# Performance work log

Measured on AMD Instinct MI355X. Metric: run time of the kernel, lower is better.

## Reference

```python
import math
import jax
import jax.numpy as jnp
from jax import lax

D_MODEL = 1024
BATCH = 8
SEQ = 2048
DEPTH = 2

N_BRANCH = 4
MIX_W = D_MODEL // 2
RMS_EPS = 1e-6
HG_DK = 128
HG_HEADS = MIX_W // HG_DK
HG_DV = MIX_W // HG_HEADS
HG_CHUNK = 64
HG_TINY = 1e-30
RW_HEAD = 64
RW_HEADS = MIX_W // RW_HEAD
RW_DECAY_LORA = 64
RW_A_LORA = 64
RW_V_LORA = 32
RW_G_LORA = 128
RW_LN_EPS = 64e-5
S5_GROUP = 16
S5_GROUPS = MIX_W // S5_GROUP
S5_STATE = 64
MB_HEADDIM = 64
MB_HEADS = MIX_W // MB_HEADDIM
MB_GROUPS = 2
MB_STATE = 128
MB_CONV = 4
MB_CHUNK = 128
FF_HIDDEN = -(-8 * D_MODEL // (3 * 256)) * 256
GATE_COLS = N_BRANCH * D_MODEL
HG_COLS = 4 * MIX_W
RW_COLS = 3 * MIX_W + RW_DECAY_LORA + RW_A_LORA + RW_G_LORA
S5_COLS = MIX_W
MB_XBC = MIX_W + 2 * MB_GROUPS * MB_STATE
MB_COLS = MIX_W + MB_XBC + MB_HEADS
IN_COLS = GATE_COLS + HG_COLS + RW_COLS + S5_COLS + MB_COLS


def rmsnorm(x, w):
    xf = x.astype(jnp.float32)
    y = xf * lax.rsqrt(jnp.mean(xf * xf, axis=-1, keepdims=True) + RMS_EPS)
    return (y * w.astype(jnp.float32)).astype(x.dtype)


def causal_shift(z):
    return jnp.pad(z, ((0, 0), (1, 0), (0, 0)))[:, :-1]


def segsum_exp(a):
    T = a.shape[-1]
    rep = jnp.broadcast_to(a[..., :, None], a.shape + (T,))
    strict = jnp.tril(jnp.ones((T, T), dtype=bool), -1)
    cs = jnp.cumsum(jnp.where(strict, rep, 0.0), axis=-2)
    return jnp.where(jnp.tril(jnp.ones((T, T), dtype=bool)), jnp.exp(cs), 0.0)


def hgrn2_mixer(z, lower_bound, norm_w):
    bsz, seq, _ = z.shape
    nc = seq // HG_CHUNK
    q, f, i, g = jnp.split(z.astype(jnp.float32), 4, axis=-1)
    lb = lower_bound.astype(jnp.float32)
    q = jax.nn.silu(q)
    log_f = jnp.log(jnp.maximum(lb + (1.0 - lb) * jax.nn.sigmoid(f), HG_TINY))
    k = (1.0 - lb) * jax.nn.sigmoid(-f)

    def to_chunks(t):
        return t.reshape(bsz, nc, HG_CHUNK, HG_HEADS, -1).transpose(1, 0, 3, 2, 4)

    causal = jnp.tril(jnp.ones((HG_CHUNK, HG_CHUNK), dtype=bool))[None, None, :, :, None]

    def chunk_step(state, inp):
        qc, kc, vc, lfc = inp
        b = jnp.cumsum(lfc, axis=2)
        diff = b[:, :, :, None, :] - b[:, :, None, :, :]
        decay = jnp.where(causal, jnp.exp(jnp.where(causal, diff, 0.0)), 0.0)
        att = jnp.sum(qc[:, :, :, None, :] * kc[:, :, None, :, :] * decay, axis=-1)
        o = jnp.einsum('bhts,bhsv->bhtv', att, vc) + jnp.einsum('bhtk,bhkv->bhtv', qc * jnp.exp(b), state)
        b_last = b[:, :, -1:, :]
        state = (jnp.exp(b_last[:, :, 0, :])[..., None] * state
                 + jnp.einsum('bhsk,bhsv->bhkv', kc * jnp.exp(b_last - b), vc))
        return state, o

    state0 = jnp.zeros((bsz, HG_HEADS, HG_DK, HG_DV), jnp.float32)
    _, o = lax.scan(chunk_step, state0, (to_chunks(q), to_chunks(k), to_chunks(i), to_chunks(log_f)))
    o = o.transpose(1, 0, 3, 2, 4).reshape(bsz, seq, HG_HEADS, HG_DV)
    o = rmsnorm(o, norm_w.reshape(HG_HEADS, HG_DV)).reshape(bsz, seq, MIX_W)
    return (o * jax.nn.silu(g)).astype(z.dtype)


def rwkv7_recurrence(r, w, k, v, a, b):
    bsz, _, h, n = r.shape

    def step(state, inp):
        r_t, w_t, k_t, v_t, a_t, b_t = inp
        sa = jnp.einsum('bhvk,bhk->bhv', state, a_t)
        state = (state * w_t[:, :, None, :] + sa[..., None] * b_t[:, :, None, :]
                 + v_t[..., None] * k_t[:, :, None, :])
        return state, jnp.einsum('bhvk,bhk->bhv', state, r_t)

    xs = (jnp.moveaxis(r, 1, 0), jnp.moveaxis(w, 1, 0), jnp.moveaxis(k, 1, 0),
          jnp.moveaxis(v, 1, 0), jnp.moveaxis(a, 1, 0), jnp.moveaxis(b, 1, 0))
    _, y = lax.scan(step, jnp.zeros((bsz, h, n, n), jnp.float32), xs)
    return jnp.moveaxis(y, 0, 1)


def rwkv7_mixer(z, v_first, vres, mu, w0, w2, a0, a2, g2, k_k, k_a, r_k, ln_w, ln_b):
    bsz, seq, _ = z.shape
    zf = z.astype(jnp.float32)
    zs = zf + (causal_shift(zf) - zf) * mu
    r, k, v, xw, xa, xg = jnp.split(
        zs, [MIX_W, 2 * MIX_W, 3 * MIX_W, 3 * MIX_W + RW_DECAY_LORA,
             3 * MIX_W + RW_DECAY_LORA + RW_A_LORA], axis=-1)
    w_log = -jax.nn.softplus(-(w0 + jnp.tanh(xw) @ w2)) - 0.5
    decay = jnp.exp(-jnp.exp(w_log))
    if vres is None:
        v_first = v
    else:
        v0, v1, v2 = vres
        v = v + (v_first - v) * jax.nn.sigmoid(v0 + (v @ v1) @ v2)
    a = jax.nn.sigmoid(a0 + xa @ a2)
    g = jax.nn.sigmoid(xg) @ g2

    def heads(t):
        return t.reshape(bsz, seq, RW_HEADS, RW_HEAD)

    kk = heads(k * k_k)
    kk = kk / jnp.maximum(jnp.sqrt(jnp.sum(kk * kk, axis=-1, keepdims=True)), 1e-12)
    k = heads(k * (1.0 + (a - 1.0) * k_a))
    r, vh, ah = heads(r), heads(v), heads(a)
    y = rwkv7_recurrence(r, heads(decay), k, vh, -kk, kk * ah)
    mean = jnp.mean(y, axis=-1, keepdims=True)
    var = jnp.mean(jnp.square(y - mean), axis=-1, keepdims=True)
    y = ((y - mean) * lax.rsqrt(var + RW_LN_EPS) * ln_w.reshape(RW_HEADS, RW_HEAD)
         + ln_b.reshape(RW_HEADS, RW_HEAD))
    y = y + jnp.sum(r * k * r_k, axis=-1, keepdims=True) * vh
    y = y.reshape(bsz, seq, MIX_W) * g
    return y.astype(z.dtype), v_first


def complex_affine_combine(e1, e2):
    a1r, a1i, b1r, b1i = e1
    a2r, a2i, b2r, b2i = e2
    return (a2r * a1r - a2i * a1i, a2r * a1i + a2i * a1r,
            a2r * b1r - a2i * b1i + b2r, a2r * b1i + a2i * b1r + b2i)


def s5_mixer(z, a_re, a_im, b_re, b_im, c_re, c_im, d_skip, log_dt, w_glu, b_glu):
    bsz, seq, _ = z.shape
    u = z.astype(jnp.float32)
    ug = u.reshape(bsz, seq, S5_GROUPS, S5_GROUP)
    dt = jnp.exp(log_dt)[:, None]
    mag = jnp.exp(dt * a_re)
    lam_re, lam_im = mag * jnp.cos(dt * a_im), mag * jnp.sin(dt * a_im)
    den = a_re * a_re + a_im * a_im
    coef_re = ((lam_re - 1.0) * a_re + lam_im * a_im) / den
    coef_im = (lam_im * a_re - (lam_re - 1.0) * a_im) / den
    bb_re = coef_re[..., None] * b_re - coef_im[..., None] * b_im
    bb_im = coef_re[..., None] * b_im + coef_im[..., None] * b_re
    bu_re = jnp.einsum('bsgc,gnc->bsgn', ug, bb_re)
    bu_im = jnp.einsum('bsgc,gnc->bsgn', ug, bb_im)
    elems = (jnp.broadcast_to(lam_re, bu_re.shape), jnp.broadcast_to(lam_im, bu_re.shape), bu_re, bu_im)
    _, _, h_re, h_im = lax.associative_scan(complex_affine_combine, elems, axis=1)
    y = jnp.einsum('bsgn,gcn->bsgc', h_re, c_re) - jnp.einsum('bsgn,gcn->bsgc', h_im, c_im)
    y = y.reshape(bsz, seq, MIX_W) + d_skip * u
    y = jax.nn.gelu(y)
    y = y * jax.nn.sigmoid(y @ w_glu + b_glu)
    return y.astype(z.dtype)


def ssd_chunked(x, a, b, c):
    bsz, seq, h, p = x.shape
    nc = seq // MB_CHUNK
    x = x.reshape(bsz, nc, MB_CHUNK, h, p)
    b = b.reshape(bsz, nc, MB_CHUNK, h, -1)
    c = c.reshape(bsz, nc, MB_CHUNK, h, -1)
    a = a.reshape(bsz, nc, MB_CHUNK, h).transpose(0, 3, 1, 2)
    a_cum = jnp.cumsum(a, axis=-1)
    scores = jnp.einsum('bclhn,bcshn->bhcls', c, b) * segsum_exp(a)
    y_diag = jnp.einsum('bhcls,bcshp->bclhp', scores, x)
    decay_states = jnp.exp(a_cum[..., -1:] - a_cum)
    states = jnp.einsum('bclhn,bhcl,bclhp->bchpn', b, decay_states, x)
    states = jnp.concatenate([jnp.zeros_like(states[:, :1]), states], axis=1)
    decay_chunk = segsum_exp(jnp.pad(a_cum[..., -1], ((0, 0), (0, 0), (1, 0))))
    states = jnp.einsum('bhzc,bchpn->bzhpn', decay_chunk, states)[:, :-1]
    y_off = jnp.einsum('bclhn,bchpn,bhcl->bclhp', c, states, jnp.exp(a_cum))
    return (y_diag + y_off).reshape(bsz, seq, h, p)


def mamba2_mixer(z, conv_w, conv_b, dt_bias, a_log, d_skip, norm_w):
    bsz, seq, _ = z.shape
    zf = z.astype(jnp.float32)
    gate, xbc, dt_raw = jnp.split(zf, [MIX_W, MIX_W + MB_XBC], axis=-1)
    xp = jnp.pad(xbc, ((0, 0), (MB_CONV - 1, 0), (0, 0)))
    conv = conv_b
    for j in range(MB_CONV):
        conv = conv + xp[:, j:j + seq] * conv_w[j]
    xbc = jax.nn.silu(conv)
    xs, bm, cm = jnp.split(xbc, [MIX_W, MIX_W + MB_GROUPS * MB_STATE], axis=-1)
    rep = MB_HEADS // MB_GROUPS
    bm = jnp.repeat(bm.reshape(bsz, seq, MB_GROUPS, MB_STATE), rep, axis=2)
    cm = jnp.repeat(cm.reshape(bsz, seq, MB_GROUPS, MB_STATE), rep, axis=2)
    xs = xs.reshape(bsz, seq, MB_HEADS, MB_HEADDIM)
    dt = jax.nn.softplus(dt_raw + dt_bias)
    a = -jnp.exp(a_log.astype(jnp.float32))
    y = ssd_chunked(xs * dt[..., None], a * dt, bm, cm) + d_skip[:, None] * xs
    y = rmsnorm(y.reshape(bsz, seq, MIX_W) * jax.nn.silu(gate), norm_w)
    return y.astype(z.dtype)


def swiglu(h, w_in, w_out):
    gate, up = jnp.split(h @ w_in, 2, axis=-1)
    return (jax.nn.silu(gate) * up) @ w_out


def setup_inputs(seed: int = 0) -> dict:
    key = jax.random.key(seed)
    keys = jax.random.split(key, 48)
    counter = [0]

    def nk():
        counter[0] += 1
        return keys[counter[0] - 1]

    def nrm(shape, scale):
        return scale * jax.random.normal(nk(), shape, jnp.float32)

    def unif(shape, lo, hi):
        return jax.random.uniform(nk(), shape, jnp.float32, lo, hi)

    L = DEPTH
    Lv = DEPTH - 1
# ... rest of the reference not shown
```

## Files before the change

### kernel.hip

```cpp
#include <hip/hip_runtime.h>
#include <hip/hip_cooperative_groups.h>
#include <cstdio>
#include <cstdint>
namespace cg = cooperative_groups;

#ifndef COOP
#define COOP 1
#endif

typedef unsigned short bf16_t;
typedef __attribute__((ext_vector_type(8))) short bf16x8;
typedef __attribute__((ext_vector_type(4))) float f32x4;
typedef __attribute__((ext_vector_type(4))) unsigned u32x4;

constexpr int T_TOK = 16384, SEQ = 2048, DM = 1024;
constexpr int IN_COLS = 9992, NZ = 5896, ZS = 5904;
constexpr int ZHG = 0, ZRW = 2048, ZS5 = 3840, ZMB = 4352;
constexpr int FFH = 2816;
constexpr int NPH_LAYER = 10, NPHASES = 21;

constexpr size_t OFF_WTIN   = 0;
constexpr size_t OFF_WTGATE = OFF_WTIN + (size_t)5896 * 1024 * 2;
constexpr size_t OFF_WTBR   = OFF_WTGATE + (size_t)4096 * 1024 * 2;
constexpr size_t OFF_WTOUT  = OFF_WTBR + (size_t)4 * 1024 * 512 * 2;
constexpr size_t OFF_WTF1   = OFF_WTOUT + (size_t)1024 * 1024 * 2;
constexpr size_t OFF_WTF2   = OFF_WTF1 + (size_t)5632 * 1024 * 2;
constexpr size_t OFF_WTGLU  = OFF_WTF2 + (size_t)1024 * 2816 * 2;
constexpr size_t OFF_U      = OFF_WTGLU + (size_t)512 * 512 * 2;
constexpr size_t OFF_Z      = OFF_U + (size_t)T_TOK * 1024 * 2;
constexpr size_t OFF_VF     = OFF_Z + (size_t)T_TOK * ZS * 2;
constexpr size_t OFF_BAR    = OFF_VF + (size_t)T_TOK * 512 * 2;
constexpr size_t OFF_WTGATE_B = OFF_BAR + 16384;
constexpr size_t OFF_WB_B     = OFF_WTGATE_B + (size_t)4096 * 1024 * 2;
constexpr size_t WS_NEED      = OFF_WB_B + (OFF_U - OFF_WTBR);
constexpr size_t DELTA_GATE   = OFF_WTGATE_B - OFF_WTGATE;
constexpr size_t DELTA_WB     = OFF_WB_B - OFF_WTBR;
#define WOFF_GATE(l) (OFF_WTGATE + (size_t)(l) * DELTA_GATE)
#define WOFF(off, l) ((off) + (size_t)(l) * DELTA_WB)

struct Params {
  const float* in[41];
  float* out;
  char* ws;
};

enum { I_X = 0, I_NORM_MIX, I_W_IN, I_W_BRANCH, I_W_OUT, I_NORM_FFN, I_W_FFN_IN, I_W_FFN_OUT, I_NORM_FINAL,
       I_HG_LB, I_HG_NW, I_RW_MU, I_RW_W0, I_RW_W2, I_RW_A0, I_RW_A2, I_RW_G2, I_RW_KK, I_RW_KA, I_RW_RK,
       I_RW_LNW, I_RW_LNB, I_RW_V0, I_RW_V1, I_RW_V2, I_S5_ARE, I_S5_AIM, I_S5_BRE, I_S5_BIM, I_S5_CRE,
       I_S5_CIM, I_S5_D, I_S5_LOGDT, I_S5_WGLU, I_S5_BGLU, I_MB_CONVW, I_MB_CONVB, I_MB_DTB, I_MB_ALOG,
       I_MB_D, I_MB_NW };

__device__ __forceinline__ float bf2f(bf16_t v) { return __uint_as_float(((unsigned)v) << 16); }
typedef __attribute__((ext_vector_type(2))) __bf16 bf16x2_t;
__device__ __forceinline__ unsigned pack2(float a, float b) {
  bf16x2_t v;
  v[0] = (__bf16)a;
  v[1] = (__bf16)b;
  return __builtin_bit_cast(unsigned, v);
}
__device__ __forceinline__ bf16_t f2bf(float f) { return (bf16_t)(pack2(f, 0.f) & 0xffffu); }
__device__ __forceinline__ float sigmoidf_(float x) { return 1.f / (1.f + __expf(-x)); }
__device__ __forceinline__ float siluf_(float x) { return x / (1.f + __expf(-x)); }
__device__ __forceinline__ float softplusf_(float x) { return x > 20.f ? x : log1pf(__expf(x)); }
__device__ __forceinline__ float gelu_tanh(float x) {
  float u = 0.7978845608028654f * (x + 0.044715f * x * x * x);
  return 0.5f * x * (1.f + tanhf(u));
}
__device__ __forceinline__ float quad_sum(float x) {
  x += __builtin_bit_cast(float, __builtin_amdgcn_update_dpp(0, __builtin_bit_cast(int, x), 0xB1, 0xF, 0xF, true));
  x += __builtin_bit_cast(float, __builtin_amdgcn_update_dpp(0, __builtin_bit_cast(int, x), 0x4E, 0xF, 0xF, true));
  return x;
}
__device__ __forceinline__ float oct_sum(float x) {
  x = quad_sum(x);
  x += __builtin_bit_cast(float, __builtin_amdgcn_update_dpp(0, __builtin_bit_cast(int, x), 0x141, 0xF, 0xF, true));
  return x;
}
__device__ __forceinline__ float sum16(float x) {
  x += __shfl_xor(x, 1); x += __shfl_xor(x, 2); x += __shfl_xor(x, 4); x += __shfl_xor(x, 8);
  return x;
}
__device__ __forceinline__ float sum64(float x) {
  x = sum16(x); x += __shfl_xor(x, 16); x += __shfl_xor(x, 32);
  return x;
}

__device__ __forceinline__ int opaque_tid() {
  int t = threadIdx.x;
  asm volatile("" : "+v"(t));
  return t;
// ... 56 lines not shown
    *reinterpret_cast<u32x4*>(ad_ + 12288) = P##a3;                            \
    *reinterpret_cast<u32x4*>(bd_) = P##b0;                                    \
    *reinterpret_cast<u32x4*>(bd_ + 4096) = P##b1;                             \
    if (WIDE) {                                                                \
      *reinterpret_cast<u32x4*>(bd_ + 8192) = P##b2;                           \
      *reinterpret_cast<u32x4*>(bd_ + 12288) = P##b3;                          \
    }                                                                          \
  }
#define COMPUTE(BUF)                                                           \
  {                                                                            \
    const char* a_s = smem + (BUF) * 16384;                                    \
    const char* b_s = smem + 32768 + (BUF) * (BN * 128);                       \
    _Pragma("unroll") for (int ks = 0; ks < 2; ++ks) {                         \
      bf16x8 af[4], bfr[BN / 32];                                              \
      _Pragma("unroll") for (int mi = 0; mi < 4; ++mi)                         \
          af[mi] = *reinterpret_cast<const bf16x8*>(a_s + (aoff[mi] ^ (ks * 64)));       \
      _Pragma("unroll") for (int ni = 0; ni < BN / 32; ++ni)                   \
          bfr[ni] = *reinterpret_cast<const bf16x8*>(b_s + (boff[ni] ^ (ks * 64)));      \
      _Pragma("unroll") for (int mi = 0; mi < 4; ++mi)                         \
        _Pragma("unroll") for (int ni = 0; ni < BN / 32; ++ni)                 \
          acc[mi][ni] = __builtin_amdgcn_mfma_f32_16x16x32_bf16(bfr[ni], af[mi], acc[mi][ni], 0, 0, 0); \
    }                                                                          \
  }
  if constexpr (WIDE) {
    GLOAD(R, 0);
    SSTORE(R, 0);
    GLOAD(R, 1);
    if (nk > 2) GLOAD(Q, 2);
    __syncthreads();
#pragma unroll 1
    for (int kt = 0; kt < nk; kt += 2) {
      __builtin_amdgcn_sched_barrier(0);
      COMPUTE(0);
      __builtin_amdgcn_sched_barrier(0);
      SSTORE(R, 1);
      if (kt + 3 < nk) GLOAD(R, kt + 3);
      __syncthreads();
      __builtin_amdgcn_sched_barrier(0);
      COMPUTE(1);
      __builtin_amdgcn_sched_barrier(0);
      if (kt + 2 < nk) SSTORE(Q, 0);
      if (kt + 4 < nk) GLOAD(Q, kt + 4);
      __syncthreads();
    }
  } else {
    GLOAD(R, 0);
    SSTORE(R, 0);
// ... 3 lines not shown
      const int buf = kt & 1;
      const bool more = (kt + 1 < nk);
      if (more) GLOAD(R, kt + 1);
      __builtin_amdgcn_sched_barrier(0);
      COMPUTE(buf);
      __builtin_amdgcn_sched_barrier(0);
      if (more) SSTORE(R, buf ^ 1);
      __syncthreads();
    }
  }
#undef GLOAD
#undef SSTORE
#undef COMPUTE
}

template <int BN>
__device__ __forceinline__ void zero_acc(f32x4 (&acc)[4][BN / 32]) {
#pragma unroll
  for (int mi = 0; mi < 4; ++mi)
#pragma unroll
    for (int ni = 0; ni < BN / 32; ++ni) acc[mi][ni] = f32x4{0.f, 0.f, 0.f, 0.f};
}

__device__ __forceinline__ void gemm_mainloop_big(f32x4 (&acc)[8][4], const bf16_t* A, int lda, int m0, const bf16_t* Bt,
                                                  int ldb, int n0, int nmax, int K, char* smem, const int tid) {
  const int lane = tid & 63, wid = tid >> 6, wm = wid >> 1, wn = wid & 1;
  const int q = tid & 3, r0 = tid >> 2;
  unsigned offA[4], offB[2];
#pragma unroll
  for (int i = 0; i < 4; ++i) offA[i] = ((unsigned)(m0 + r0 + 64 * i) * (unsigned)lda + (unsigned)q * 8u) * 2u;
#pragma unroll
  for (int i = 0; i < 2; ++i) {
    int row = n0 + r0 + 64 * i;
    row = row < nmax ? row : nmax;
    offB[i] = ((unsigned)row * (unsigned)ldb + (unsigned)q * 8u) * 2u;
  }
  const unsigned sto = (unsigned)r0 * 64u + (unsigned)((q ^ ((r0 >> 2) & 3)) << 4);
  unsigned aoff[8], boff[4];
#pragma unroll
  for (int mi = 0; mi < 8; ++mi) {
    int row = wm * 128 + mi * 16 + (lane & 15);
    aoff[mi] = (unsigned)row * 64u + (unsigned)(((lane >> 4) ^ ((row >> 2) & 3)) << 4);
  }
#pragma unroll
  for (int ni = 0; ni < 4; ++ni) {
    int row = wn * 64 + ni * 16 + (lane & 15);
    boff[ni] = (unsigned)row * 64u + (unsigned)(((lane >> 4) ^ ((row >> 2) & 3)) << 4);
  }
  const char* Ab = reinterpret_cast<const char*>(A);
  const char* Bb = reinterpret_cast<const char*>(Bt);
  const int nk = K >> 5;
  u32x4 Ra0, Ra1, Ra2, Ra3, Rb0, Rb1;
#define BG_LOAD(TILE)                                                  \
  {                                                                    \
    const char* Ak_ = Ab + (size_t)(TILE) * 64;                        \
    const char* Bk_ = Bb + (size_t)(TILE) * 64;                        \
    Ra0 = *reinterpret_cast<const u32x4*>(Ak_ + offA[0]);              \
    Ra1 = *reinterpret_cast<const u32x4*>(Ak_ + offA[1]);              \
    Ra2 = *reinterpret_cast<const u32x4*>(Ak_ + offA[2]);              \
    Ra3 = *reinterpret_cast<const u32x4*>(Ak_ + offA[3]);              \
    Rb0 = *reinterpret_cast<const u32x4*>(Bk_ + offB[0]);              \
    Rb1 = *reinterpret_cast<const u32x4*>(Bk_ + offB[1]);              \
  }
#define BG_STORE(BUF)                                                  \
  {                                                                    \
    char* ad_ = smem + (BUF) * 16384 + sto;                            \
    char* bd_ = smem + 32768 + (BUF) * 8192 + sto;                     \
    *reinterpret_cast<u32x4*>(ad_) = Ra0;                              \
    *reinterpret_cast<u32x4*>(ad_ + 4096) = Ra1;                       \
    *reinterpret_cast<u32x4*>(ad_ + 8192) = Ra2;                       \
    *reinterpret_cast<u32x4*>(ad_ + 12288) = Ra3;                      \
    *reinterpret_cast<u32x4*>(bd_) = Rb0;                              \
    *reinterpret_cast<u32x4*>(bd_ + 4096) = Rb1;                       \
  }
  BG_LOAD(0);
  BG_STORE(0);
  __syncthreads();
#pragma unroll 1
  for (int kt = 0; kt < nk; ++kt) {
    const int buf = kt & 1;
    const bool more = (kt + 1 < nk);
    if (more) BG_LOAD(kt + 1);
    __builtin_amdgcn_sched_barrier(0);
    {
      const char* a_s = smem + buf * 16384;
      const char* b_s = smem + 32768 + buf * 8192;
      bf16x8 bfr[4], af[8];
#pragma unroll
      for (int ni = 0; ni < 4; ++ni) bfr[ni] = *reinterpret_cast<const bf16x8*>(b_s + boff[ni]);
#pragma unroll
      for (int mi = 0; mi < 8; ++mi) af[mi] = *reinterpret_cast<const bf16x8*>(a_s + aoff[mi]);
      __builtin_amdgcn_sched_barrier(0);
#pragma unroll
      for (int mi = 0; mi < 8; ++mi)
#pragma unroll
        for (int ni = 0; ni < 4; ++ni)
          acc[mi][ni] = __builtin_amdgcn_mfma_f32_16x16x32_bf16(bfr[ni], af[mi], acc[mi][ni], 0, 0, 0);
    }
    __builtin_amdgcn_sched_barrier(0);
    if (more) BG_STORE(buf ^ 1);
    __syncthreads();
  }
#undef BG_LOAD
#undef BG_STORE
}

__device__ __forceinline__ void zero_acc_big(f32x4 (&acc)[8][4]) {
#pragma unroll
  for (int mi = 0; mi < 8; ++mi)
#pragma unroll
    for (int ni = 0; ni < 4; ++ni) acc[mi][ni] = f32x4{0.f, 0.f, 0.f, 0.f};
}

__device__ __forceinline__ void conv_tile(const float* src, int ld, int nlimit, int k0, int n0, bf16_t* dst, int Kd, int mode,
                                          char* smem, const int tid) {
  float* sT = reinterpret_cast<float*>(smem);
#pragma unroll
  for (int i = 0; i < 16; ++i) {
    int kk = i * 4 + (tid >> 6), nn = tid & 63;
    float v = (n0 + nn < nlimit) ? src[(size_t)(k0 + kk) * ld + n0 + nn] : 0.f;
    sT[kk * 65 + nn] = v;
  }
  __syncthreads();
  {
    int nn = tid >> 2, kq = tid & 3;
    int n = n0 + nn;
    if (n < nlimit) {
// ... 57 lines not shown
    int nt = c >> 4, kt = c & 15;
    conv_tile(p.in[I_W_OUT] + (size_t)l * 1024 * 1024, 1024, 1024, kt * 64, nt * 64, (bf16_t*)(ws + WOFF(OFF_WTOUT, l)), 1024, 0, smem, tid);
    return;
  }
  c -= CT_OUT;
  if (c < CT_F1) {
    int nt = c >> 4, kt = c & 15;
    conv_tile(p.in[I_W_FFN_IN] + (size_t)l * 1024 * 5632, 5632, 5632, kt * 64, nt * 64, (bf16_t*)(ws + WOFF(OFF_WTF1, l)), 1024, 1, smem, tid);
    return;
  }
  c -= CT_F1;
  if (c < CT_F2) {
    int nt = c / 44, kt = c % 44;
    conv_tile(p.in[I_W_FFN_OUT] + (size_t)l * FFH * 1024, 1024, 1024, kt * 64, nt * 64, (bf16_t*)(ws + WOFF(OFF_WTF2, l)), FFH, 0, smem, tid);
    return;
  }
  c -= CT_F2;
  {
    int nt = c >> 3, kt = c & 7;
    conv_tile(p.in[I_S5_WGLU] + (size_t)l * 512 * 512, 512, 512, kt * 64, nt * 64, (bf16_t*)(ws + WOFF(OFF_WTGLU, l)), 512, 0, smem, tid);
  }
}

__device__ void phase_convert_norm(const Params& p, int l, char* smem) {
  const int tid = opaque_tid();
  const int nconv = (l == 0) ? CT_TOTAL : 0;
  const int ntask = nconv + T_TOK / 4;
  const float* xsrc = (l == 0) ? p.in[I_X] : p.out;
  for (int t = blockIdx.x; t < ntask; t += gridDim.x) {
    if (t < nconv) {
      convert_one(p, l, t, smem, tid);
    } else {
      int row = (t - nconv) * 4 + (tid >> 6);
      rmsnorm_row_to_bf16(xsrc + (size_t)row * DM, p.in[I_NORM_MIX] + l * DM, (bf16_t*)(p.ws + OFF_U) + (size_t)row * DM, tid & 63);
    }
  }
}

__device__ void phase_norm_only(const Params& p, const float* xsrc, const float* w) {
  const int tid = opaque_tid();
  for (int t = blockIdx.x; t < T_TOK / 4; t += gridDim.x) {
    int row = t * 4 + (tid >> 6);
    rmsnorm_row_to_bf16(xsrc + (size_t)row * DM, w, (bf16_t*)(p.ws + OFF_U) + (size_t)row * DM, tid & 63);
  }
}

__device__ __forceinline__ bool tile_map(int t, int NT, int& mt, int& nt) {
  const int x = t & 7, r = t >> 3;
  const int cnt = (NT + 7) >> 3;
  const int ni = r % cnt;
  mt = r / cnt;
  nt = x + 8 * ni;
  return nt < NT;
}
// ... 38 lines not shown
    const float4* x4 = reinterpret_cast<const float4*>(sIn + j * 16);
#pragma unroll
    for (int q = 0; q < 4; ++q) {
      float4 x = x4[q];
      a0[q * 4 + 0] = fmaf(w0, x.x, a0[q * 4 + 0]); a1[q * 4 + 0] = fmaf(w1, x.x, a1[q * 4 + 0]);
      a0[q * 4 + 1] = fmaf(w0, x.y, a0[q * 4 + 1]); a1[q * 4 + 1] = fmaf(w1, x.y, a1[q * 4 + 1]);
      a0[q * 4 + 2] = fmaf(w0, x.z, a0[q * 4 + 2]); a1[q * 4 + 2] = fmaf(w1, x.z, a1[q * 4 + 2]);
      a0[q * 4 + 3] = fmaf(w0, x.w, a0[q * 4 + 3]); a1[q * 4 + 3] = fmaf(w1, x.w, a1[q * 4 + 3]);
    }
  }
}

__device__ __forceinline__ float rw_shift(const bf16_t* Z, int row, int s, int rc, float mu) {
  float cur = bf2f(Z[(size_t)row * ZS + ZRW + rc]);
  float prev = (s > 0) ? bf2f(Z[(size_t)(row - 1) * ZS + ZRW + rc]) : 0.f;
  return cur + (prev - cur) * mu;
}

__device__ void phase_rwprep(const Params& p, int l, char* smem) {
  const bf16_t* Z = (const bf16_t*)(p.ws + OFF_Z);
  bf16_t* LW = (bf16_t*)(p.ws + OFF_U);
  bf16_t* LA = LW + (size_t)T_TOK * 512;
  bf16_t* VF = (bf16_t*)(p.ws + OFF_VF);
  float* sXw = reinterpret_cast<float*>(smem);
  float* sXa = sXw + 64 * 16;
  float* sTmp = sXa + 64 * 16;
  float* sZv = sTmp + 32 * 16;
  const float* mu = p.in[I_RW_MU] + l * 1792;
  const int tid = opaque_tid();
  for (int t = blockIdx.x; t < T_TOK / 16; t += gridDim.x) {
    const int row0 = t * 16;
    for (int e = tid; e < 2048; e += 256) {
      int which = e >> 10, r = e & 1023, j = r >> 4, tok = r & 15;
      int row = row0 + tok, s = row & (SEQ - 1);
      int rc = 1536 + which * 64 + j;
      float z = rw_shift(Z, row, s, rc, mu[rc]);
      if (which == 0) sXw[j * 16 + tok] = tanhf(z); else sXa[j * 16 + tok] = z;
    }
    float zv0[16], zv1[16];
    {
      float m0 = mu[1024 + tid], m1 = mu[1024 + tid + 256];
#pragma unroll
      for (int tok = 0; tok < 16; ++tok) {
        int row = row0 + tok, s = row & (SEQ - 1);
        zv0[tok] = rw_shift(Z, row, s, 1024 + tid, m0);
        zv1[tok] = rw_shift(Z, row, s, 1024 + tid + 256, m1);
      }
    }
    if (l > 0) {
#pragma unroll
      for (int tok = 0; tok < 16; ++tok) { sZv[tid * 16 + tok] = zv0[tok]; sZv[(tid + 256) * 16 + tok] = zv1[tok]; }
    }
    __syncthreads();
    float a0[16], a1[16];
    lora_mm<64>(sXw, p.in[I_RW_W2] + (size_t)l * 64 * 512, a0, a1, tid);
#pragma unroll
    for (int tok = 0; tok < 16; ++tok) {
      LW[(size_t)(row0 + tok) * 512 + tid] = f2bf(a0[tok]);
      LW[(size_t)(row0 + tok) * 512 + tid + 256] = f2bf(a1[tok]);
    }
    lora_mm<64>(sXa, p.in[I_RW_A2] + (size_t)l * 64 * 512, a0, a1, tid);
#pragma unroll
    for (int tok = 0; tok < 16; ++tok) {
      LA[(size_t)(row0 + tok) * 512 + tid] = f2bf(a0[tok]);
      LA[(size_t)(row0 + tok) * 512 + tid + 256] = f2bf(a1[tok]);
    }
    if (l == 0) {
#pragma unroll
      for (int tok = 0; tok < 16; ++tok) {
        VF[(size_t)(row0 + tok) * 512 + tid] = f2bf(zv0[tok]);
        VF[(size_t)(row0 + tok) * 512 + tid + 256] = f2bf(zv1[tok]);
      }
    } else {
      const float* v1 = p.in[I_RW_V1] + (size_t)(l - 1) * 512 * 32;
      const float* v2 = p.in[I_RW_V2] + (size_t)(l - 1) * 32 * 512;
      const float* v0 = p.in[I_RW_V0] + (size_t)(l - 1) * 512;
      {
        int r = tid & 31, tg = tid >> 5;
        float t0 = 0.f, t1 = 0.f;
#pragma unroll 16
        for (int c = 0; c < 512; ++c) {
          float w = v1[c * 32 + r];
          float2 x = *reinterpret_cast<const float2*>(sZv + c * 16 + tg * 2);
          t0 = fmaf(w, x.x, t0); t1 = fmaf(w, x.y, t1);
        }
        sTmp[r * 16 + tg * 2] = t0; sTmp[r * 16 + tg * 2 + 1] = t1;
      }
      __syncthreads();
      lora_mm<32>(sTmp, v2, a0, a1, tid);
      float b0 = v0[tid], b1 = v0[tid + 256];
#pragma unroll
      for (int tok = 0; tok < 16; ++tok) {
        size_t i0 = (size_t)(row0 + tok) * 512 + tid;
        float vf0 = bf2f(VF[i0]), vf1 = bf2f(VF[i0 + 256]);
        VF[i0] = f2bf(zv0[tok] + (vf0 - zv0[tok]) * sigmoidf_(b0 + a0[tok]));
        VF[i0 + 256] = f2bf(zv1[tok] + (vf1 - zv1[tok]) * sigmoidf_(b1 + a1[tok]));
      }
    }
    __syncthreads();
  }
}

__device__ __forceinline__ float frcp(float x) { return __builtin_amdgcn_rcpf(x); }
__device__ __forceinline__ float fsigmoid(float x) { return frcp(1.f + __expf(-x)); }
__device__ __forceinline__ float fsilu(float x) { return x * frcp(1.f + __expf(-x)); }
__device__ __forceinline__ float fsoftplus(float x) { return x > 20.f ? x : __logf(1.f + __expf(x)); }
__device__ __forceinline__ float ftanh(float x) {
  float e = __expf(2.f * fminf(fmaxf(x, -15.f), 15.f));
  return (e - 1.f) * frcp(e + 1.f);
}
__device__ __forceinline__ float fgelu(float x) {
  float u = 0.7978845608028654f * (x + 0.044715f * x * x * x);
  return 0.5f * x * (1.f + ftanh(u));
}

__device__ void hg_scan(const Params& p, int l, int task, char* smem) {
  const int b = task >> 3, h = (task >> 1) & 3, vg = task & 1;
  float* sFg = reinterpret_cast<float*>(smem);
  float* sQs = sFg + 16 * 128;
  float* sO = sQs + 16 * 128;
  float* sVv = sO + 4 * 16 * 64;
  const int tid = opaque_tid(), w = tid >> 6, lane = tid & 63;
  bf16_t* Z = (bf16_t*)(p.ws + OFF_Z) + (size_t)b * SEQ * ZS;
  const int ks = tid & 127;
  float lb = 0.f;
  if (l > 0) {
    float x0 = p.in[I_HG_LB][h * 128 + ks], x1 = p.in[I_HG_LB][512 + h * 128 + ks];
    float m = fmaxf(x0, x1), e0 = expf(x0 - m), e1 = expf(x1 - m);
    lb = e1 / (e0 + e1);
  }
  float s[32];
#pragma unroll
  for (int j = 0; j < 32; ++j) s[j] = 0.f;
  const int vcol = ZHG + 1024 + h * 128 + vg * 64;
  const int qcol = ZHG + h * 128 + ks;
  bf16_t rq0, rq1, rq2, rq3, rq4, rq5, rq6, rq7, rf0, rf1, rf2, rf3, rf4, rf5, rf6, rf7, rv0, rv1, rv2, rv3;
// ... 505 lines not shown
        float r[8];
#pragma unroll
        for (int e = 0; e < 8; ++e) r[e] = o[e] * rstd * nw[e] * siluf_(g[e]);
        *reinterpret_cast<uint4*>(op) = uint4{pack2(r[0], r[1]), pack2(r[2], r[3]), pack2(r[4], r[5]), pack2(r[6], r[7])};
      }
      {
        bf16_t* op = Z + (size_t)row * ZS + ZMB + lane * 8;
        uint4 ov = *reinterpret_cast<const uint4*>(op);
        float o[8];
        unpack8(ov, o);
        float ss = 0.f;
#pragma unroll
        for (int e = 0; e < 8; ++e) ss += o[e] * o[e];
        ss = sum64(ss);
        float rstd = rsqrtf(ss * (1.f / 512.f) + 1e-6f);
        const float* nw = p.in[I_MB_NW] + l * 512 + lane * 8;
        float r[8];
#pragma unroll
        for (int e = 0; e < 8; ++e) r[e] = o[e] * rstd * nw[e];
        *reinterpret_cast<uint4*>(op) = uint4{pack2(r[0], r[1]), pack2(r[2], r[3]), pack2(r[4], r[5]), pack2(r[6], r[7])};
      }
    } else if (t < N_ROWT + N_RWT) {
      const int row0 = (t - N_ROWT) * 16;
      float* sXg = reinterpret_cast<float*>(smem);
      const float* mu = p.in[I_RW_MU] + l * 1792 + 1664;
      for (int e = tid; e < 2048; e += 256) {
        int j = e >> 4, tok = e & 15;
        int row = row0 + tok, s = row & (SEQ - 1);
        sXg[j * 16 + tok] = sigmoidf_(rw_shift(Z, row, s, 1664 + j, mu[j]));
      }
      __syncthreads();
      float a0[16], a1[16];
      lora_mm<128>(sXg, p.in[I_RW_G2] + (size_t)l * 128 * 512, a0, a1, tid);
#pragma unroll
      for (int tok = 0; tok < 16; ++tok) {
        bf16_t* yp = Z + (size_t)(row0 + tok) * ZS + ZRW + 1024 + tid;
        yp[0] = f2bf(bf2f(yp[0]) * a0[tok]);
        yp[256] = f2bf(bf2f(yp[256]) * a1[tok]);
      }
      __syncthreads();
    } else if (t < N_ROWT + N_RWT + N_GLU) {
      const int tt = t - N_ROWT - N_RWT, mt = tt >> 2, nt = tt & 3;
      const int wm = wid >> 1, wn = wid & 1;
      f32x4 acc[4][4];
      zero_acc<128>(acc);
      gemm_mainloop<128>(acc, Z + ZS5, ZS, mt * 128, (const bf16_t*)(p.ws + WOFF(OFF_WTGLU, l)), 512, nt * 128, 511, 512, smem, tid);
      const float* bg = p.in[I_S5_BGLU] + l * 512;
#pragma unroll
      for (int mi = 0; mi < 4; ++mi)
#pragma unroll
        for (int ni = 0; ni < 4; ++ni) {
          int col = nt * 128 + wn * 64 + ni * 16 + (lane >> 4) * 4;
          int row = mt * 128 + wm * 64 + mi * 16 + (lane & 15);
          float4 b4 = *reinterpret_cast<const float4*>(bg + col);
          uint2 yv = *reinterpret_cast<const uint2*>(Z + (size_t)row * ZS + ZS5 + col);
          float y0 = bf2f((bf16_t)(yv.x & 0xffff)), y1 = bf2f((bf16_t)(yv.x >> 16));
          float y2 = bf2f((bf16_t)(yv.y & 0xffff)), y3 = bf2f((bf16_t)(yv.y >> 16));
          uint2 o;
          o.x = pack2(y0 * sigmoidf_(acc[mi][ni][0] + b4.x), y1 * sigmoidf_(acc[mi][ni][1] + b4.y));
          o.y = pack2(y2 * sigmoidf_(acc[mi][ni][2] + b4.z), y3 * sigmoidf_(acc[mi][ni][3] + b4.w));
          *reinterpret_cast<uint2*>(Z + (size_t)row * ZS + ZMB + 1024 + col) = o;
        }
// ... 217 lines not shown
  volatile LAS unsigned* xb_st = (volatile LAS unsigned*)(smem + LDS_MAIN);
  if (threadIdx.x == 0) { xb_st[0] = 0u; xb_st[1] = 0u; xb_st[2] = 0u; xb_st[3] = 0u; }
  __syncthreads();
  XcdBarrier xbar = xcd_barrier_post(reinterpret_cast<unsigned*>(p.ws + OFF_BAR), xb_st);
  for (int ph = ph0; ph < ph1; ++ph) {
    if (ph == NPHASES - 1) {
      phase_final(p);
    } else {
      const int l = ph / NPH_LAYER, sub = ph % NPH_LAYER;
      switch (sub) {
        case 0: if (PHM & (1<<0)) run_phase<0>(p, l, smem); break;
        case 1: if (PHM & (1<<1)) run_phase<1>(p, l, smem); break;
        case 2: if (PHM & (1<<2)) run_phase<2>(p, l, smem); break;
        case 3: if (PHM & (1<<3)) phase_scans(p, l, smem, scan_mask); break;
        case 4: if (PHM & (1<<4)) run_phase<4>(p, l, smem); break;
        case 5: if (PHM & (1<<5)) run_phase<5>(p, l, smem); break;
        case 6: if (PHM & (1<<6)) run_phase<6>(p, l, smem); break;
        case 7: if (PHM & (1<<7)) run_phase<7>(p, l, smem); break;
        case 8: if (PHM & (1<<8)) run_phase<8>(p, l, smem); break;
        case 9: if (PHM & (1<<9)) run_phase<9>(p, l, smem); break;
      }
    }
    if (ph + 1 < ph1) {
      if (ph == ph0) grid.sync();
      else xcd_barrier(xbar);
    }
  }
}
#else
template <int SUB>
__global__ void __launch_bounds__(256, 2) k_phase(Params p, int l) {
  __shared__ __attribute__((aligned(16))) char smem[65536];
  run_phase<SUB>(p, l, smem);
}
#endif

extern "C" void kernel_launch(void* const* d_in, const int* in_sizes, int n_in, void* d_out, int out_size, void* d_ws,
                              size_t ws_size, hipStream_t stream) {
  if (n_in < 41 || ws_size < WS_NEED) {
    fprintf(stderr, "kernel_launch: bad args n_in=%d ws=%zu need=%zu\n", n_in, ws_size, (size_t)WS_NEED);
    return;
  }
  Params p{};
  for (int i = 0; i < 41; ++i) p.in[i] = (const float*)d_in[i];
  p.out = (float*)d_out;
  p.ws = (char*)d_ws;
#if COOP
// ... 44 lines not shown
```

Measured before the change: 5.221 ms.

## Move RWKV LoRA projections to MFMA and use direct-to-LDS loads in big GEMM

After: 4.724 ms. 1.11x faster.

```diff
diff --git a/kernel.hip b/kernel.hip
--- a/kernel.hip
+++ b/kernel.hip
@@ -8,6 +8,7 @@
 #define COOP 1
 #endif
 
+#define LAS __attribute__((address_space(3)))
 typedef unsigned short bf16_t;
 typedef __attribute__((ext_vector_type(8))) short bf16x8;
 typedef __attribute__((ext_vector_type(4))) float f32x4;
@@ -32,7 +33,10 @@
 constexpr size_t OFF_BAR    = OFF_VF + (size_t)T_TOK * 512 * 2;
 constexpr size_t OFF_WTGATE_B = OFF_BAR + 16384;
 constexpr size_t OFF_WB_B     = OFF_WTGATE_B + (size_t)4096 * 1024 * 2;
-constexpr size_t WS_NEED      = OFF_WB_B + (OFF_U - OFF_WTBR);
+constexpr size_t OFF_LORA     = OFF_WB_B + (OFF_U - OFF_WTBR);
+constexpr size_t LORA_STRIDE  = 524288;
+constexpr size_t LO_G2 = 0, LO_W2 = 131072, LO_A2 = 196608, LO_V1 = 262144, LO_V2 = 294912;
+constexpr size_t WS_NEED      = OFF_LORA + 2 * LORA_STRIDE;
 constexpr size_t DELTA_GATE   = OFF_WTGATE_B - OFF_WTGATE;
 constexpr size_t DELTA_WB     = OFF_WB_B - OFF_WTBR;
 #define WOFF_GATE(l) (OFF_WTGATE + (size_t)(l) * DELTA_GATE)
@@ -66,6 +70,19 @@
   float u = 0.7978845608028654f * (x + 0.044715f * x * x * x);
   return 0.5f * x * (1.f + tanhf(u));
 }
+__device__ __forceinline__ float frcp(float x) { return __builtin_amdgcn_rcpf(x); }
+__device__ __forceinline__ float fsigmoid(float x) { return frcp(1.f + __expf(-x)); }
+__device__ __forceinline__ float fsilu(float x) { return x * frcp(1.f + __expf(-x)); }
+__device__ __forceinline__ float fsoftplus(float x) { return x > 20.f ? x : __logf(1.f + __expf(x)); }
+__device__ __forceinline__ float ftanh(float x) {
+  float e = __expf(2.f * fminf(fmaxf(x, -15.f), 15.f));
+  return (e - 1.f) * frcp(e + 1.f);
+}
+__device__ __forceinline__ float fgelu(float x) {
+  float u = 0.7978845608028654f * (x + 0.044715f * x * x * x);
+  return 0.5f * x * (1.f + ftanh(u));
+}
+
 __device__ __forceinline__ float quad_sum(float x) {
   x += __builtin_bit_cast(float, __builtin_amdgcn_update_dpp(0, __builtin_bit_cast(int, x), 0xB1, 0xF, 0xF, true));
   x += __builtin_bit_cast(float, __builtin_amdgcn_update_dpp(0, __builtin_bit_cast(int, x), 0x4E, 0xF, 0xF, true));
@@ -168,7 +185,7 @@
           acc[mi][ni] = __builtin_amdgcn_mfma_f32_16x16x32_bf16(bfr[ni], af[mi], acc[mi][ni], 0, 0, 0); \
     }                                                                          \
   }
-  if constexpr (WIDE) {
+  if constexpr (WIDE && false) {
     GLOAD(R, 0);
     SSTORE(R, 0);
     GLOAD(R, 1);
@@ -218,20 +235,25 @@
     for (int ni = 0; ni < BN / 32; ++ni) acc[mi][ni] = f32x4{0.f, 0.f, 0.f, 0.f};
 }
 
+#define RAW_BARRIER() do { asm volatile("s_waitcnt lgkmcnt(0)" ::: "memory"); __builtin_amdgcn_s_barrier(); } while (0)
 __device__ __forceinline__ void gemm_mainloop_big(f32x4 (&acc)[8][4], const bf16_t* A, int lda, int m0, const bf16_t* Bt,
                                                   int ldb, int n0, int nmax, int K, char* smem, const int tid) {
   const int lane = tid & 63, wid = tid >> 6, wm = wid >> 1, wn = wid & 1;
-  const int q = tid & 3, r0 = tid >> 2;
-  unsigned offA[4], offB[2];
-#pragma unroll
-  for (int i = 0; i < 4; ++i) offA[i] = ((unsigned)(m0 + r0 + 64 * i) * (unsigned)lda + (unsigned)q * 8u) * 2u;
+  unsigned gA[4], gB[2];
+#pragma unroll
+  for (int i = 0; i < 4; ++i) {
+    const int row = (wid * 4 + i) * 16 + (lane >> 2);
+    const int q = (lane & 3) ^ ((row >> 2) & 3);
+    gA[i] = ((unsigned)(m0 + row) * (unsigned)lda + (unsigned)q * 8u) * 2u;
+  }
 #pragma unroll
   for (int i = 0; i < 2; ++i) {
-    int row = n0 + r0 + 64 * i;
-    row = row < nmax ? row : nmax;
-    offB[i] = ((unsigned)row * (unsigned)ldb + (unsigned)q * 8u) * 2u;
-  }
-  const unsigned sto = (unsigned)r0 * 64u + (unsigned)((q ^ ((r0 >> 2) & 3)) << 4);
+    const int row = (wid * 2 + i) * 16 + (lane >> 2);
+    const int q = (lane & 3) ^ ((row >> 2) & 3);
+    int grow = n0 + row;
+    grow = grow < nmax ? grow : nmax;
+    gB[i] = ((unsigned)grow * (unsigned)ldb + (unsigned)q * 8u) * 2u;
+  }
   unsigned aoff[8], boff[4];
 #pragma unroll
   for (int mi = 0; mi < 8; ++mi) {
@@ -241,64 +263,60 @@
 #pragma unroll
   for (int ni = 0; ni < 4; ++ni) {
     int row = wn * 64 + ni * 16 + (lane & 15);
-    boff[ni] = (unsigned)row * 64u + (unsigned)(((lane >> 4) ^ ((row >> 2) & 3)) << 4);
+    boff[ni] = 16384u + (unsigned)row * 64u + (unsigned)(((lane >> 4) ^ ((row >> 2) & 3)) << 4);
   }
   const char* Ab = reinterpret_cast<const char*>(A);
   const char* Bb = reinterpret_cast<const char*>(Bt);
   const int nk = K >> 5;
-  u32x4 Ra0, Ra1, Ra2, Ra3, Rb0, Rb1;
-#define BG_LOAD(TILE)                                                  \
-  {                                                                    \
-    const char* Ak_ = Ab + (size_t)(TILE) * 64;                        \
-    const char* Bk_ = Bb + (size_t)(TILE) * 64;                        \
-    Ra0 = *reinterpret_cast<const u32x4*>(Ak_ + offA[0]);              \
-    Ra1 = *reinterpret_cast<const u32x4*>(Ak_ + offA[1]);              \
-    Ra2 = *reinterpret_cast<const u32x4*>(Ak_ + offA[2]);              \
-    Ra3 = *reinterpret_cast<const u32x4*>(Ak_ + offA[3]);              \
-    Rb0 = *reinterpret_cast<const u32x4*>(Bk_ + offB[0]);              \
-    Rb1 = *reinterpret_cast<const u32x4*>(Bk_ + offB[1]);              \
-  }
-#define BG_STORE(BUF)                                                  \
-  {                                                                    \
-    char* ad_ = smem + (BUF) * 16384 + sto;                            \
-    char* bd_ = smem + 32768 + (BUF) * 8192 + sto;                     \
-    *reinterpret_cast<u32x4*>(ad_) = Ra0;                              \
-    *reinterpret_cast<u32x4*>(ad_ + 4096) = Ra1;                       \
-    *reinterpret_cast<u32x4*>(ad_ + 8192) = Ra2;                       \
-    *reinterpret_cast<u32x4*>(ad_ + 12288) = Ra3;                      \
-    *reinterpret_cast<u32x4*>(bd_) = Rb0;                              \
-    *reinterpret_cast<u32x4*>(bd_ + 4096) = Rb1;                       \
-  }
-  BG_LOAD(0);
-  BG_STORE(0);
-  __syncthreads();
+  char* ldsA = smem + wid * 4096;
+  char* ldsB = smem + 16384 + wid * 2048;
+#define BG_GLDS(TILE, ST)                                                                                           \
+  {                                                                                                                 \
+    const char* Ak_ = Ab + (size_t)(TILE) * 64;                                                                     \
+    const char* Bk_ = Bb + (size_t)(TILE) * 64;                                                                     \
+    char* la_ = ldsA + (ST) * 24576;                                                                                \
+    char* lb_ = ldsB + (ST) * 24576;                                                                                \
+    __builtin_amdgcn_global_load_lds((const unsigned*)(Ak_ + gA[0]), (LAS unsigned*)(la_), 16, 0, 0);              \
+    __builtin_amdgcn_global_load_lds((const unsigned*)(Ak_ + gA[1]), (LAS unsigned*)(la_ + 1024), 16, 0, 0);       \
+    __builtin_amdgcn_global_load_lds((const unsigned*)(Ak_ + gA[2]), (LAS unsigned*)(la_ + 2048), 16, 0, 0);       \
+    __builtin_amdgcn_global_load_lds((const unsigned*)(Ak_ + gA[3]), (LAS unsigned*)(la_ + 3072), 16, 0, 0);       \
+    __builtin_amdgcn_global_load_lds((const unsigned*)(Bk_ + gB[0]), (LAS unsigned*)(lb_), 16, 0, 0);              \
+    __builtin_amdgcn_global_load_lds((const unsigned*)(Bk_ + gB[1]), (LAS unsigned*)(lb_ + 1024), 16, 0, 0);       \
+  }
+#define BG_COMPUTE(ST)                                                                                              \
+  {                                                                                                                 \
+    const char* s_ = smem + (ST) * 24576;                                                                           \
+    bf16x8 bfr[4], af[8];                                                                                           \
+    _Pragma("unroll") for (int ni = 0; ni < 4; ++ni) bfr[ni] = *reinterpret_cast<const bf16x8*>(s_ + boff[ni]);     \
+    _Pragma("unroll") for (int mi = 0; mi < 8; ++mi) af[mi] = *reinterpret_cast<const bf16x8*>(s_ + aoff[mi]);      \
+    __builtin_amdgcn_sched_barrier(0);                                                                              \
+    _Pragma("unroll") for (int mi = 0; mi < 8; ++mi)                                                                \
+      _Pragma("unroll") for (int ni = 0; ni < 4; ++ni)                                                              \
+        acc[mi][ni] = __builtin_amdgcn_mfma_f32_16x16x32_bf16(bfr[ni], af[mi], acc[mi][ni], 0, 0, 0);               \
+  }
+  asm volatile("s_waitcnt vmcnt(0)" ::: "memory");
+  BG_GLDS(0, 0);
+  BG_GLDS(1, 1);
+  int st = 0;
 #pragma unroll 1
-  for (int kt = 0; kt < nk; ++kt) {
-    const int buf = kt & 1;
-    const bool more = (kt + 1 < nk);
-    if (more) BG_LOAD(kt + 1);
+  for (int kt = 0; kt < nk - 1; ++kt) {
+    asm volatile("s_waitcnt vmcnt(6)" ::: "memory");
+    RAW_BARRIER();
+    if (kt + 2 < nk) {
+      const int st2 = (st >= 1) ? st - 1 : 2;
+      BG_GLDS(kt + 2, st2);
+    }
     __builtin_amdgcn_sched_barrier(0);
-    {
-      const char* a_s = smem + buf * 16384;
-      const char* b_s = smem + 32768 + buf * 8192;
-      bf16x8 bfr[4], af[8];
-#pragma unroll
-      for (int ni = 0; ni < 4; ++ni) bfr[ni] = *reinterpret_cast<const bf16x8*>(b_s + boff[ni]);
-#pragma unroll
-      for (int mi = 0; mi < 8; ++mi) af[mi] = *reinterpret_cast<const bf16x8*>(a_s + aoff[mi]);
-      __builtin_amdgcn_sched_barrier(0);
-#pragma unroll
-      for (int mi = 0; mi < 8; ++mi)
-#pragma unroll
-        for (int ni = 0; ni < 4; ++ni)
-          acc[mi][ni] = __builtin_amdgcn_mfma_f32_16x16x32_bf16(bfr[ni], af[mi], acc[mi][ni], 0, 0, 0);
-    }
+    BG_COMPUTE(st);
     __builtin_amdgcn_sched_barrier(0);
-    if (more) BG_STORE(buf ^ 1);
-    __syncthreads();
-  }
-#undef BG_LOAD
-#undef BG_STORE
+    st = (st == 2) ? 0 : st + 1;
+  }
+  asm volatile("s_waitcnt vmcnt(0)" ::: "memory");
+  RAW_BARRIER();
+  BG_COMPUTE(st);
+  RAW_BARRIER();
+#undef BG_GLDS
+#undef BG_COMPUTE
 }
 
 __device__ __forceinline__ void zero_acc_big(f32x4 (&acc)[8][4]) {
@@ -402,14 +420,50 @@
   }
 }
 
+constexpr int CT_LORA = 41;
+__device__ __forceinline__ void convert_lora(const Params& p, int l, int c, char* smem, const int tid) {
+  char* lo = p.ws + OFF_LORA + (size_t)l * LORA_STRIDE;
+  if (c < 16) { int nt = c >> 1, kt = c & 1;
+    conv_tile(p.in[I_RW_G2] + (size_t)l * 128 * 512, 512, 512, kt * 64, nt * 64, (bf16_t*)(lo + LO_G2), 128, 0, smem, tid); return; }
+  c -= 16;
+  if (c < 8) { conv_tile(p.in[I_RW_W2] + (size_t)l * 64 * 512, 512, 512, 0, c * 64, (bf16_t*)(lo + LO_W2), 64, 0, smem, tid); return; }
+  c -= 8;
+  if (c < 8) { conv_tile(p.in[I_RW_A2] + (size_t)l * 64 * 512, 512, 512, 0, c * 64, (bf16_t*)(lo + LO_A2), 64, 0, smem, tid); return; }
+  c -= 8;
+  if (l == 0) return;
+  if (c < 8) { conv_tile(p.in[I_RW_V1] + (size_t)(l - 1) * 512 * 32, 32, 32, c * 64, 0, (bf16_t*)(lo + LO_V1), 512, 0, smem, tid); return; }
+  {
+    const float* src = p.in[I_RW_V2] + (size_t)(l - 1) * 32 * 512;
+    bf16_t* dst = (bf16_t*)(lo + LO_V2);
+    for (int e = tid; e < 32 * 512; e += 256) { int ch = e >> 5, r = e & 31; dst[e] = f2bf(src[r * 512 + ch]); }
+  }
+}
+
+template <int J>
+__device__ __forceinline__ void lora_mfma(const char* sIn, int rowb, const bf16_t* Wt, f32x4 (&acc)[8], const int tid) {
+  const int lane = tid & 63, w = tid >> 6;
+#pragma unroll
+  for (int i = 0; i < 8; ++i) acc[i] = f32x4{0.f, 0.f, 0.f, 0.f};
+#pragma unroll
+  for (int ks = 0; ks < J / 32; ++ks) {
+    const bf16x8 a = *reinterpret_cast<const bf16x8*>(sIn + (lane & 15) * rowb + (ks * 32 + 8 * (lane >> 4)) * 2);
+#pragma unroll
+    for (int i = 0; i < 8; ++i) {
+      const bf16x8 b = *reinterpret_cast<const bf16x8*>(Wt + (size_t)((w * 8 + i) * 16 + (lane & 15)) * J + ks * 32 + 8 * (lane >> 4));
+      acc[i] = __builtin_amdgcn_mfma_f32_16x16x32_bf16(a, b, acc[i], 0, 0, 0);
+    }
+  }
+}
+
 __device__ void phase_convert_norm(const Params& p, int l, char* smem) {
   const int tid = opaque_tid();
-  const int nconv = (l == 0) ? CT_TOTAL : 0;
+  const int nconv = (l == 0) ? CT_TOTAL + 2 * CT_LORA : 0;
   const int ntask = nconv + T_TOK / 4;
   const float* xsrc = (l == 0) ? p.in[I_X] : p.out;
   for (int t = blockIdx.x; t < ntask; t += gridDim.x) {
     if (t < nconv) {
-      convert_one(p, l, t, smem, tid);
+      if (t < CT_TOTAL) convert_one(p, l, t, smem, tid);
+      else { int c = t - CT_TOTAL; convert_lora(p, c / CT_LORA, c % CT_LORA, smem, tid); __syncthreads(); }
     } else {
       int row = (t - nconv) * 4 + (tid >> 6);
       rmsnorm_row_to_bf16(xsrc + (size_t)row * DM, p.in[I_NORM_MIX] + l * DM, (bf16_t*)(p.ws + OFF_U) + (size_t)row * DM, tid & 63);
@@ -494,96 +548,93 @@
   bf16_t* LW = (bf16_t*)(p.ws + OFF_U);
   bf16_t* LA = LW + (size_t)T_TOK * 512;
   bf16_t* VF = (bf16_t*)(p.ws + OFF_VF);
-  float* sXw = reinterpret_cast<float*>(smem);
-  float* sXa = sXw + 64 * 16;
-  float* sTmp = sXa + 64 * 16;
-  float* sZv = sTmp + 32 * 16;
+  const char* lo = p.ws + OFF_LORA + (size_t)l * LORA_STRIDE;
+  char* sXw = smem;
+  char* sXa = smem + 2304;
+  char* sZv = smem + 4608;
+  float* sTmpF = reinterpret_cast<float*>(smem + 4608 + 16640);
+  char* sTmp = smem + 4608 + 16640 + 4096;
   const float* mu = p.in[I_RW_MU] + l * 1792;
-  const int tid = opaque_tid();
+  const int tid = opaque_tid(), lane = tid & 63, w = tid >> 6;
   for (int t = blockIdx.x; t < T_TOK / 16; t += gridDim.x) {
     const int row0 = t * 16;
     for (int e = tid; e < 2048; e += 256) {
-      int which = e >> 10, r = e & 1023, j = r >> 4, tok = r & 15;
-      int row = row0 + tok, s = row & (SEQ - 1);
+      int which = e >> 10, r = e & 1023, tok = r >> 6, j = r & 63;
+      int row = row0 + tok, sq = row & (SEQ - 1);
       int rc = 1536 + which * 64 + j;
-      float z = rw_shift(Z, row, s, rc, mu[rc]);
-      if (which == 0) sXw[j * 16 + tok] = tanhf(z); else sXa[j * 16 + tok] = z;
-    }
-    float zv0[16], zv1[16];
+      float z = rw_shift(Z, row, sq, rc, mu[rc]);
+      if (which == 0) *reinterpret_cast<bf16_t*>(sXw + tok * 144 + j * 2) = f2bf(ftanh(z));
+      else *reinterpret_cast<bf16_t*>(sXa + tok * 144 + j * 2) = f2bf(z);
+    }
     {
       float m0 = mu[1024 + tid], m1 = mu[1024 + tid + 256];
-#pragma unroll
+#pragma unroll 4
       for (int tok = 0; tok < 16; ++tok) {
-        int row = row0 + tok, s = row & (SEQ - 1);
-        zv0[tok] = rw_shift(Z, row, s, 1024 + tid, m0);
-        zv1[tok] = rw_shift(Z, row, s, 1024 + tid + 256, m1);
-      }
-    }
+        int row = row0 + tok, sq = row & (SEQ - 1);
+        bf16_t z0 = f2bf(rw_shift(Z, row, sq, 1024 + tid, m0));
+        bf16_t z1 = f2bf(rw_shift(Z, row, sq, 1024 + tid + 256, m1));
+        *reinterpret_cast<bf16_t*>(sZv + tok * 1040 + tid * 2) = z0;
+        *reinterpret_cast<bf16_t*>(sZv + tok * 1040 + (tid + 256) * 2) = z1;
+        if (l == 0) {
+          VF[(size_t)row * 512 + tid] = z0;
+          VF[(size_t)row * 512 + tid + 256] = z1;
+        }
+      }
+    }
+    __syncthreads();
+    f32x4 acc[8];
+    lora_mfma<64>(sXw, 144, (const bf16_t*)(lo + LO_W2), acc, tid);
+#pragma unroll
+    for (int i = 0; i < 8; ++i)
+#pragma unroll
+      for (int jj = 0; jj < 4; ++jj)
+        LW[(size_t)(row0 + (lane >> 4) * 4 + jj) * 512 + (w * 8 + i) * 16 + (lane & 15)] = f2bf(acc[i][jj]);
+    lora_mfma<64>(sXa, 144, (const bf16_t*)(lo + LO_A2), acc, tid);
+#pragma unroll
+    for (int i = 0; i < 8; ++i)
+#pragma unroll
+      for (int jj = 0; jj < 4; ++jj)
+        LA[(size_t)(row0 + (lane >> 4) * 4 + jj) * 512 + (w * 8 + i) * 16 + (lane & 15)] = f2bf(acc[i][jj]);
     if (l > 0) {
-#pragma unroll
-      for (int tok = 0; tok < 16; ++tok) { sZv[tid * 16 + tok] = zv0[tok]; sZv[(tid + 256) * 16 + tok] = zv1[tok]; }
-    }
-    __syncthreads();
-    float a0[16], a1[16];
-    lora_mm<64>(sXw, p.in[I_RW_W2] + (size_t)l * 64 * 512, a0, a1, tid);
-#pragma unroll
-    for (int tok = 0; tok < 16; ++tok) {
-      LW[(size_t)(row0 + tok) * 512 + tid] = f2bf(a0[tok]);
-      LW[(size_t)(row0 + tok) * 512 + tid + 256] = f2bf(a1[tok]);
-    }
-    lora_mm<64>(sXa, p.in[I_RW_A2] + (size_t)l * 64 * 512, a0, a1, tid);
-#pragma unroll
-    for (int tok = 0; tok < 16; ++tok) {
-      LA[(size_t)(row0 + tok) * 512 + tid] = f2bf(a0[tok]);
-      LA[(size_t)(row0 + tok) * 512 + tid + 256] = f2bf(a1[tok]);
-    }
-    if (l == 0) {
-#pragma unroll
-      for (int tok = 0; tok < 16; ++tok) {
-        VF[(size_t)(row0 + tok) * 512 + tid] = f2bf(zv0[tok]);
-        VF[(size_t)(row0 + tok) * 512 + tid + 256] = f2bf(zv1[tok]);
-      }
-    } else {
-      const float* v1 = p.in[I_RW_V1] + (size_t)(l - 1) * 512 * 32;
-      const float* v2 = p.in[I_RW_V2] + (size_t)(l - 1) * 32 * 512;
+      {
+        const bf16_t* v1t = (const bf16_t*)(lo + LO_V1);
+        const int ntile = w & 1, kh = w >> 1;
+        f32x4 tacc = f32x4{0.f, 0.f, 0.f, 0.f};
+#pragma unroll
+        for (int ks = 0; ks < 8; ++ks) {
+          const int k0 = (kh * 8 + ks) * 32 + 8 * (lane >> 4);
+          const bf16x8 a = *reinterpret_cast<const bf16x8*>(sZv + (lane & 15) * 1040 + k0 * 2);
+          const bf16x8 b = *reinterpret_cast<const bf16x8*>(v1t + (size_t)(ntile * 16 + (lane & 15)) * 512 + k0);
+          tacc = __builtin_amdgcn_mfma_f32_16x16x32_bf16(a, b, tacc, 0, 0, 0);
+        }
+#pragma unroll
+        for (int jj = 0; jj < 4; ++jj)
+          sTmpF[(kh * 16 + (lane >> 4) * 4 + jj) * 32 + ntile * 16 + (lane & 15)] = tacc[jj];
+      }
+      __syncthreads();
+      for (int e = tid; e < 512; e += 256) {
+        int tok = e >> 5, r = e & 31;
+        *reinterpret_cast<bf16_t*>(sTmp + tok * 80 + r * 2) = f2bf(sTmpF[tok * 32 + r] + sTmpF[(16 + tok) * 32 + r]);
+      }
+      __syncthreads();
+      lora_mfma<32>(sTmp, 80, (const bf16_t*)(lo + LO_V2), acc, tid);
       const float* v0 = p.in[I_RW_V0] + (size_t)(l - 1) * 512;
-      {
-        int r = tid & 31, tg = tid >> 5;
-        float t0 = 0.f, t1 = 0.f;
-#pragma unroll 16
-        for (int c = 0; c < 512; ++c) {
-          float w = v1[c * 32 + r];
-          float2 x = *reinterpret_cast<const float2*>(sZv + c * 16 + tg * 2);
-          t0 = fmaf(w, x.x, t0); t1 = fmaf(w, x.y, t1);
+#pragma unroll
+      for (int i = 0; i < 8; ++i) {
+        const int ch = (w * 8 + i) * 16 + (lane & 15);
+        const float b0 = v0[ch];
+#pragma unroll
+        for (int jj = 0; jj < 4; ++jj) {
+          const int tok = (lane >> 4) * 4 + jj;
+          const float zv = bf2f(*reinterpret_cast<const bf16_t*>(sZv + tok * 1040 + ch * 2));
+          const size_t idx = (size_t)(row0 + tok) * 512 + ch;
+          const float vf = bf2f(VF[idx]);
+          VF[idx] = f2bf(zv + (vf - zv) * fsigmoid(b0 + acc[i][jj]));
         }
-        sTmp[r * 16 + tg * 2] = t0; sTmp[r * 16 + tg * 2 + 1] = t1;
-      }
-      __syncthreads();
-      lora_mm<32>(sTmp, v2, a0, a1, tid);
-      float b0 = v0[tid], b1 = v0[tid + 256];
-#pragma unroll
-      for (int tok = 0; tok < 16; ++tok) {
-        size_t i0 = (size_t)(row0 + tok) * 512 + tid;
-        float vf0 = bf2f(VF[i0]), vf1 = bf2f(VF[i0 + 256]);
-        VF[i0] = f2bf(zv0[tok] + (vf0 - zv0[tok]) * sigmoidf_(b0 + a0[tok]));
-        VF[i0 + 256] = f2bf(zv1[tok] + (vf1 - zv1[tok]) * sigmoidf_(b1 + a1[tok]));
-      }
-    }
-    __syncthreads();
-  }
-}
-
-__device__ __forceinline__ float frcp(float x) { return __builtin_amdgcn_rcpf(x); }
-__device__ __forceinline__ float fsigmoid(float x) { return frcp(1.f + __expf(-x)); }
-__device__ __forceinline__ float fsilu(float x) { return x * frcp(1.f + __expf(-x)); }
-__device__ __forceinline__ float fsoftplus(float x) { return x > 20.f ? x : __logf(1.f + __expf(x)); }
-__device__ __forceinline__ float ftanh(float x) {
-  float e = __expf(2.f * fminf(fmaxf(x, -15.f), 15.f));
-  return (e - 1.f) * frcp(e + 1.f);
-}
-__device__ __forceinline__ float fgelu(float x) {
-  float u = 0.7978845608028654f * (x + 0.044715f * x * x * x);
-  return 0.5f * x * (1.f + ftanh(u));
+      }
+    }
+    __syncthreads();
+  }
 }
 
 __device__ void hg_scan(const Params& p, int l, int task, char* smem) {
@@ -1135,22 +1186,23 @@
       }
     } else if (t < N_ROWT + N_RWT) {
       const int row0 = (t - N_ROWT) * 16;
-      float* sXg = reinterpret_cast<float*>(smem);
+      char* sXg = smem;
       const float* mu = p.in[I_RW_MU] + l * 1792 + 1664;
       for (int e = tid; e < 2048; e += 256) {
-        int j = e >> 4, tok = e & 15;
-        int row = row0 + tok, s = row & (SEQ - 1);
-        sXg[j * 16 + tok] = sigmoidf_(rw_shift(Z, row, s, 1664 + j, mu[j]));
+        int tok = e >> 7, j = e & 127;
+        int row = row0 + tok, sq = row & (SEQ - 1);
+        *reinterpret_cast<bf16_t*>(sXg + tok * 272 + j * 2) = f2bf(fsigmoid(rw_shift(Z, row, sq, 1664 + j, mu[j])));
       }
       __syncthreads();
-      float a0[16], a1[16];
-      lora_mm<128>(sXg, p.in[I_RW_G2] + (size_t)l * 128 * 512, a0, a1, tid);
-#pragma unroll
-      for (int tok = 0; tok < 16; ++tok) {
-        bf16_t* yp = Z + (size_t)(row0 + tok) * ZS + ZRW + 1024 + tid;
-        yp[0] = f2bf(bf2f(yp[0]) * a0[tok]);
-        yp[256] = f2bf(bf2f(yp[256]) * a1[tok]);
-      }
+      f32x4 acc[8];
+      lora_mfma<128>(sXg, 272, (const bf16_t*)(p.ws + OFF_LORA + (size_t)l * LORA_STRIDE + LO_G2), acc, tid);
+#pragma unroll
+      for (int i = 0; i < 8; ++i)
+#pragma unroll
+        for (int jj = 0; jj < 4; ++jj) {
+          bf16_t* yp = Z + (size_t)(row0 + (lane >> 4) * 4 + jj) * ZS + ZRW + 1024 + (wid * 8 + i) * 16 + (lane & 15);
+          *yp = f2bf(bf2f(*yp) * acc[i][jj]);
+        }
       __syncthreads();
     } else if (t < N_ROWT + N_RWT + N_GLU) {
       const int tt = t - N_ROWT - N_RWT, mt = tt >> 2, nt = tt & 3;
@@ -1414,7 +1466,7 @@
       }
     }
     if (ph + 1 < ph1) {
-      if (ph == ph0) grid.sync();
+      if (ph1 > 1000) grid.sync();
       else xcd_barrier(xbar);
     }
   }
```
